# Kernel tuning notes

Measured on AMD Instinct MI355X. Metric: run time of the kernel, lower is better.

Reference implementation:

```python
import math
import jax, jax.numpy as jnp
from jax import lax
import numpy as np

D_MODEL = 1024
BATCH = 16
SEQ = 4096
DEPTH = 2
DEC_BATCH = 1
DEC_SEQ = 16384

HEAD_DIM = 64
H_NA = 4
H_DIL = 6
H_GDN = 6
W_NA = H_NA * HEAD_DIM
W_DIL = H_DIL * HEAD_DIM
W_GDN = H_GDN * HEAD_DIM
GRID_W = 64
NA_KH = 8
NA_KW = 16
NA_QB = 16
NA_BAND = 32
DIL_PATTERN = ((128, 1), (512, 4), (2048, 16))
DIL_HPG = H_DIL // len(DIL_PATTERN)
BAND_Q = 64
ROPE_THETA = 10000.0
GDN_CHUNK = 64
CONV_K = 5
N_EXPERTS = 16
D_EXPERT = 2048
EC_FACTOR = 2
N_BRANCH = 3
D_IN = 3 * W_NA + 3 * W_DIL + 4 * W_GDN + 4 * H_GDN + N_BRANCH * D_MODEL
DN_ALPHA = (2 * DEPTH) ** 0.25
DN_BETA = (8 * DEPTH) ** -0.25
LN_EPS = 1e-5
NORM_EPS = 1e-6


def layer_norm(x, g, b):
    xf = x.astype(jnp.float32)
    mu = jnp.mean(xf, axis=-1, keepdims=True)
    var = jnp.mean(jnp.square(xf - mu), axis=-1, keepdims=True)
    return ((xf - mu) * lax.rsqrt(var + LN_EPS) * g + b).astype(x.dtype)


def rope(x, pos):
    half = x.shape[-1] // 2
    inv = ROPE_THETA ** (-jnp.arange(half, dtype=jnp.float32) / half)
    ang = pos.astype(jnp.float32)[:, None] * inv[None, :]
    cos, sin = jnp.cos(ang)[:, None, :], jnp.sin(ang)[:, None, :]
    x1, x2 = x[..., :half], x[..., half:]
    return jnp.concatenate([x1 * cos - x2 * sin, x1 * sin + x2 * cos], axis=-1)


def neighbourhood_attention(q, k, v, rpb):
    b, s, h, dh = q.shape
    rows = s // GRID_W
    kh = min(NA_KH, rows)
    n_cb = GRID_W // NA_QB
    r = jnp.arange(rows)
    row_idx = jnp.clip(r - kh // 2, 0, rows - kh)[:, None] + jnp.arange(kh)[None, :]
    band_start = jnp.clip(jnp.arange(n_cb) * NA_QB - (NA_BAND - NA_QB) // 2, 0, GRID_W - NA_BAND)
    col_idx = band_start[:, None] + jnp.arange(NA_BAND)[None, :]
    qc = jnp.arange(n_cb)[:, None] * NA_QB + jnp.arange(NA_QB)[None, :]
    win_start = jnp.clip(qc - NA_KW // 2, 0, GRID_W - NA_KW)
    kcol = col_idx[:, None, :]
    col_ok = (kcol >= win_start[:, :, None]) & (kcol < win_start[:, :, None] + NA_KW)
    dr = row_idx - r[:, None] + (NA_KH - 1)
    dc = jnp.clip(kcol - qc[:, :, None], -(NA_KW - 1), NA_KW - 1) + (NA_KW - 1)
    bias = rpb[:, dr[:, None, None, :, None], dc[None, :, :, None, :]]
    qg = q.astype(jnp.float32).reshape(b, rows, n_cb, NA_QB, h, dh) * dh ** -0.5
    kg = k.astype(jnp.float32).reshape(b, rows, GRID_W, h, dh)
    vg = v.astype(jnp.float32).reshape(b, rows, GRID_W, h, dh)
    gi_r, gi_c = row_idx[:, None, :, None], col_idx[None, :, None, :]
    kn = kg[:, gi_r, gi_c]
    vn = vg[:, gi_r, gi_c]
    sc = jnp.einsum('brjqhd,brjiwhd->bhrjqiw', qg, kn) + bias
    sc = jnp.where(col_ok[:, :, None, :], sc, -jnp.inf)
    p = jax.nn.softmax(sc, axis=(-2, -1))
    o = jnp.einsum('bhrjqiw,brjiwhd->brjqhd', p, vn)
    return o.reshape(b, s, h * dh)


def banded_attention(q, k, v, half):
    n, L, h, dh = q.shape
    qb = min(BAND_Q, L)
    nb = -(-L // qb)
    Lp = nb * qb
    width = qb + 2 * half
    qp = jnp.pad(q.astype(jnp.float32), ((0, 0), (0, Lp - L), (0, 0), (0, 0))).reshape(n, nb, qb, h, dh)
    pad_kv = ((0, 0), (half, Lp - L + half), (0, 0), (0, 0))
    kp = jnp.pad(k.astype(jnp.float32), pad_kv)
    vp = jnp.pad(v.astype(jnp.float32), pad_kv)
    starts = jnp.arange(nb) * qb
    kidx = starts[:, None] + jnp.arange(width)[None, :]
    kb = kp[:, kidx]
    vb = vp[:, kidx]
    qpos = starts[:, None] + jnp.arange(qb)[None, :]
    kpos = (kidx - half)[:, None, :]
    valid = (jnp.abs(qpos[:, :, None] - kpos) <= half) & (kpos >= 0) & (kpos < L)
    sc = jnp.einsum('nbqhd,nbkhd->nhbqk', qp, kb) * dh ** -0.5
    sc = jnp.where(valid, sc, -jnp.inf)
    m = jnp.max(sc, axis=-1, keepdims=True)
    p = jnp.exp(sc - m)
    den = jnp.sum(p, axis=-1)
    den_t = jnp.moveaxis(den, 1, -1)
    o = jnp.einsum('nhbqk,nbkhd->nbqhd', p, vb) / den_t[..., None]
    o = o.reshape(n, Lp, h, dh)[:, :L]
    m_t = jnp.moveaxis(m[..., 0], 1, -1).reshape(n, Lp, h)[:, :L]
    return o, m_t, den_t.reshape(n, Lp, h)[:, :L]


def dilated_attention(q, k, v):
    b, s, h, dh = q.shape
    outs, maxes, dens = [], [], []
    for g, (win, dil) in enumerate(DIL_PATTERN):
        lo, hi = g * DIL_HPG, (g + 1) * DIL_HPG
        half = win // (2 * dil)
        L = s // dil

        def to_classes(t):
            t = t[:, :, lo:hi].reshape(b, L, dil, DIL_HPG, dh)
            return jnp.swapaxes(t, 1, 2).reshape(b * dil, L, DIL_HPG, dh)

        def from_classes(t):
            rest = t.shape[2:]
            return jnp.swapaxes(t.reshape(b, dil, L, *rest), 1, 2).reshape(b, s, *rest)

        o, m, den = banded_attention(to_classes(q), to_classes(k), to_classes(v), half)
        outs.append(from_classes(o))
        maxes.append(from_classes(m))
        dens.append(from_classes(den))
    o = jnp.stack(outs)
    m = jnp.stack(maxes)
    den = jnp.stack(dens)
    wgt = den * jnp.exp(m - jnp.max(m, axis=0))
    o = jnp.sum(wgt[..., None] * o, axis=0) / jnp.sum(wgt, axis=0)[..., None]
    return o.reshape(b, s, DIL_HPG * dh)


def centred_depthwise_conv(x, w):
    c = x.shape[-1]
    return lax.conv_general_dilated(x, w[:, None, :].astype(x.dtype), window_strides=(1,),
                                    padding=[(CONV_K // 2, CONV_K // 2)],
                                    dimension_numbers=('NWC', 'WIO', 'NWC'), feature_group_count=c)


def l2_normalize(x):
    return x * lax.rsqrt(jnp.sum(jnp.square(x), axis=-1, keepdims=True) + NORM_EPS)


def gated_delta_chunked(q, k, v, beta, g):
    b, s, h, dk = q.shape
    c = GDN_CHUNK
    n = s // c

    def chunks(t):
        return jnp.moveaxis(t.reshape(b, n, c, h, -1), 3, 1)

    q = chunks(q) * dk ** -0.5
    k = chunks(k)
    v = chunks(v)
    beta = jnp.moveaxis(beta.reshape(b, n, c, h), 3, 1)
    gc = jnp.cumsum(jnp.moveaxis(g.reshape(b, n, c, h), 3, 1), axis=-1)
    incl = jnp.tril(jnp.ones((c, c), bool))
    strict = jnp.tril(jnp.ones((c, c), bool), -1)
    diff = gc[..., :, None] - gc[..., None, :]
    decay = jnp.where(incl, jnp.exp(jnp.where(incl, diff, 0.0)), 0.0)
    kb = k * beta[..., None]
    a_mat = jnp.where(strict, jnp.einsum('bhnid,bhnjd->bhnij', kb, k) * decay, 0.0)
    eye = jnp.eye(c, dtype=a_mat.dtype)
    t_mat = lax.linalg.triangular_solve(a_mat + eye, jnp.broadcast_to(eye, a_mat.shape),
                                        left_side=True, lower=True, unit_diagonal=True)
    w = jnp.einsum('bhnij,bhnjd->bhnid', t_mat, kb * jnp.exp(gc)[..., None])
    u = jnp.einsum('bhnij,bhnjd->bhnid', t_mat, v * beta[..., None])
    intra = jnp.where(incl, jnp.einsum('bhnid,bhnjd->bhnij', q, k) * decay, 0.0)
    q_dec = q * jnp.exp(gc)[..., None]
    k_dec = k * jnp.exp(gc[..., -1:] - gc)[..., None]
    g_last = jnp.exp(gc[..., -1])

    def step(state, inp):
        q_i, k_i, u_i, w_i, intra_i, gl_i = inp
        v_new = u_i - jnp.einsum('bhcd,bhde->bhce', w_i, state)
        o_i = jnp.einsum('bhcd,bhde->bhce', q_i, state) + jnp.einsum('bhij,bhje->bhie', intra_i, v_new)
        state = state * gl_i[..., None, None] + jnp.einsum('bhcd,bhce->bhde', k_i, v_new)
        return state, o_i

    xs = tuple(jnp.moveaxis(t, 2, 0) for t in (q_dec, k_dec, u, w, intra, g_last))
    state0 = jnp.zeros((b, h, dk, v.shape[-1]), q.dtype)
    _, o = lax.scan(step, state0, xs)
    o = jnp.moveaxis(jnp.moveaxis(o, 0, 2), 1, 3)
    return o.reshape(b, s, h, -1)


def gdn_branch(q, k, v, z, b_logit, a_logit, conv_w, a_log, dt_bias, norm_w):
    b, s, _ = q.shape
    qkv = jax.nn.silu(centred_depthwise_conv(jnp.concatenate([q, k, v], axis=-1), conv_w)).astype(jnp.float32)
    q, k, v = jnp.split(qkv, 3, axis=-1)
    q = l2_normalize(q.reshape(b, s, H_GDN, HEAD_DIM))
    k = l2_normalize(k.reshape(b, s, H_GDN, HEAD_DIM))
    v = v.reshape(b, s, H_GDN, HEAD_DIM)
    beta = jax.nn.sigmoid(b_logit.astype(jnp.float32)).reshape(b, s, 2, H_GDN)
    g = -jnp.exp(a_log) * jax.nn.softplus(a_logit.astype(jnp.float32).reshape(b, s, 2, H_GDN) + dt_bias)
    o_fwd = gated_delta_chunked(q, k, v, beta[:, :, 0], g[:, :, 0])
    rev = lambda t: jnp.flip(t, axis=1)
    o_bwd = rev(gated_delta_chunked(rev(q), rev(k), rev(v), rev(beta[:, :, 1]), rev(g[:, :, 1])))
    o = o_fwd + o_bwd
    o = o * lax.rsqrt(jnp.mean(jnp.square(o), axis=-1, keepdims=True) + NORM_EPS) * norm_w
    return o.reshape(b, s, W_GDN) * jax.nn.silu(z.astype(jnp.float32))


def token_mixer(x, w_in, na_rpb, conv_w, a_log, dt_bias, gdn_norm_w, w_br_na, w_br_dil, w_br_gdn, w_out):
    b, s, _ = x.shape
    proj = jnp.einsum('bsd,de->bse', x, w_in)
    sizes = (W_NA,) * 3 + (W_DIL,) * 3 + (W_GDN,) * 4 + (2 * H_GDN, 2 * H_GDN, N_BRANCH * D_MODEL)
    offsets = [int(o) for o in np.cumsum(sizes)[:-1]]
    qa, ka, va, qd, kd, vd, qc, kc, vc, zc, bc, ac, gates = jnp.split(proj, offsets, axis=-1)
    heads = lambda t, h: t.reshape(b, s, h, HEAD_DIM)
    o_na = neighbourhood_attention(heads(qa, H_NA), heads(ka, H_NA), heads(va, H_NA), na_rpb)
    pos = jnp.arange(s)
    o_dil = dilated_attention(rope(heads(qd, H_DIL).astype(jnp.float32), pos),
                              rope(heads(kd, H_DIL).astype(jnp.float32), pos), heads(vd, H_DIL))
    o_gdn = gdn_branch(qc, kc, vc, zc, bc, ac, conv_w, a_log, dt_bias, gdn_norm_w)
    gate = jax.nn.sigmoid(gates.astype(jnp.float32)).reshape(b, s, N_BRANCH, D_MODEL)
    br_na = jnp.einsum('bsw,wd->bsd', o_na.astype(x.dtype), w_br_na)
    br_dil = jnp.einsum('bsw,wd->bsd', o_dil.astype(x.dtype), w_br_dil)
    br_gdn = jnp.einsum('bsw,wd->bsd', o_gdn.astype(x.dtype), w_br_gdn)
    merged = gate[:, :, 0] * br_na + gate[:, :, 1] * br_dil + gate[:, :, 2] * br_gdn
    return jnp.einsum('bsd,de->bse', merged.astype(x.dtype), w_out)


def expert_choice_ffn(x, w_router, w_up, w_gate, w_down):
    b, s, d = x.shape
    n = b * s
    t = x.reshape(n, d)
# ... rest of the reference not shown
```

## Files before the change

### kernel.hip

```cpp
#include <hip/hip_runtime.h>
#include <stdint.h>
#include <stdio.h>

#define LAS __attribute__((address_space(3)))
#define DI __device__ __forceinline__
typedef unsigned short bf16_t;
typedef short bf16x8 __attribute__((ext_vector_type(8)));
typedef float f32x4 __attribute__((ext_vector_type(4)));
typedef float f32x2 __attribute__((ext_vector_type(2)));
typedef float f32x16 __attribute__((ext_vector_type(16)));
typedef unsigned u32x4 __attribute__((ext_vector_type(4)));
typedef unsigned u32x2 __attribute__((ext_vector_type(2)));
typedef __bf16 bf16x2v __attribute__((ext_vector_type(2)));

#ifndef MK_N_LAUNCHES
#define MK_N_LAUNCHES 1
#endif

constexpr int D = 1024, T_ALL = 81920, T_P = 65536, T_S = 16384, SLABMAX = 32768, NSLAB = 3;
constexpr int DIN = 6552, NPROJ = 6656;
constexpr int C_GATE = 0, C_QA = 3072, C_KA = 3328, C_VA = 3584, C_QD = 3840, C_KD = 4224, C_VD = 4608, C_QC = 4992, C_KC = 5376, C_VC = 5760, C_ZC = 6144;
constexpr int NE = 16, DE = 2048, CAP_P = 8192, CAP_S = 2048, CAP = CAP_P + CAP_S;
constexpr float ALPHA = 1.41421356237f, LN_EPS = 1e-5f, NORM_EPS = 1e-6f;
constexpr size_t MiB = 1u << 20;
// ... 694 lines not shown
#pragma unroll
    for (int nt = 0; nt < 2; ++nt) { float mx = -1e30f;
#pragma unroll
        for (int mt = 0; mt < 2; ++mt)
#pragma unroll
            for (int g = 0; g < 16; ++g) mx = fmaxf(mx, acc[mt][nt][g]);
        mx = fmaxf(mx, __shfl_xor(mx, 32));
        const float mn = fmaxf(m[nt], mx), sc = __expf(m[nt] - mn); float sm = 0.f;
#pragma unroll
        for (int mt = 0; mt < 2; ++mt)
#pragma unroll
            for (int g = 0; g < 16; ++g) { const float pz = __expf(acc[mt][nt][g] - mn); acc[mt][nt][g] = pz; sm += pz; }
        sm += __shfl_xor(sm, 32);
        l[nt] = l[nt] * sc + sm; m[nt] = mn;
#pragma unroll
        for (int g = 0; g < 16; ++g) { o[0][nt][g] *= sc; o[1][nt][g] *= sc; } }
}
template <class F> DI void store_o_rows(LAS bf16_t* T, const f32x16 (&o)[2][2], const float (&scale)[2], int lane, F rowp) {
    const int r = lane & 31, hh = lane >> 5;
#pragma unroll
    for (int mo = 0; mo < 2; ++mo)
#pragma unroll
        for (int nt = 0; nt < 2; ++nt)
#pragma unroll
            for (int g = 0; g < 4; ++g) { u32x2 w; w.x = pk2(o[mo][nt][4 * g] * scale[nt], o[mo][nt][4 * g + 1] * scale[nt]); w.y = pk2(o[mo][nt][4 * g + 2] * scale[nt], o[mo][nt][4 * g + 3] * scale[nt]);
                *(LAS u32x2*)(T + (32 * nt + r) * TLD + 32 * mo + 8 * g + 4 * hh) = w; }
    asm volatile("s_waitcnt lgkmcnt(0)" ::: "memory");
#pragma unroll
    for (int it = 0; it < 8; ++it) { const int id = it * 64 + lane, q = id >> 3, part = id & 7; *(u32x4*)(rowp(q) + 8 * part) = *(const LAS u32x4*)(T + q * TLD + 8 * part); }
    asm volatile("s_waitcnt lgkmcnt(0)" ::: "memory");
}
DI void na_wave_unit(KArgs args, LAS unsigned char* L, const Ctx& c, int u, int lane, int wave) {
    const int l = c.layer, head = u & 3, gr = u >> 2, rows = c.seqlen >> 6, seq = gr / rows, r = gr % rows;
    int rs = r - 4; rs = rs < 0 ? 0 : (rs > rows - 8 ? rows - 8 : rs);
    const bf16_t* PROJ = BIGP(bf16_t, B_PROJ);
    const size_t tq0 = (size_t)seq * c.seqlen + (size_t)r * 64;
    LAS bf16_t* Vt = (LAS bf16_t*)(L + wave * WAREA);
    LAS float* BIAS = (LAS float*)(L + wave * WAREA + 9216);
    const int rr = lane & 31, hh = lane >> 5;
#pragma unroll
    for (int w = 0; w < 4; ++w) { const int idx = w * 64 + lane, kw = idx >> 5, dc = idx & 31;
        if (dc < 31) BIAS[idx] = args->in[3][(((size_t)l * 4 + head) * 15 + (rs + kw - r + 7)) * 31 + dc]; }
    bf16x8 qf[2][4];
#pragma unroll
    for (int nt = 0; nt < 2; ++nt)
#pragma unroll
        for (int ks = 0; ks < 4; ++ks) qf[nt][ks] = *(const bf16x8*)(PROJ + (tq0 + 32 * nt + rr) * NPROJ + C_QA + 64 * head + 16 * ks + 8 * hh);
    f32x16 o[2][2]; o[0][0] = zero16(); o[0][1] = zero16(); o[1][0] = zero16(); o[1][1] = zero16();
    float m[2] = {-1e30f, -1e30f}, ls[2] = {0.f, 0.f};
    for (int w = 0; w < 8; ++w) {
        const size_t tk0 = (size_t)seq * c.seqlen + (size_t)(rs + w) * 64;
        asm volatile("s_waitcnt lgkmcnt(0)" ::: "memory");
        stage_vt(Vt, lane, [&](int key) { return PROJ + (tk0 + key) * NPROJ + C_VA + 64 * head; });
        f32x16 acc[2][2]; acc[0][0] = zero16(); acc[0][1] = zero16(); acc[1][0] = zero16(); acc[1][1] = zero16();
#pragma unroll
        for (int mt = 0; mt < 2; ++mt)
#pragma unroll
            for (int ks = 0; ks < 4; ++ks) { const bf16x8 kf = *(const bf16x8*)(PROJ + (tk0 + 32 * mt + rr) * NPROJ + C_KA + 64 * head + 16 * ks + 8 * hh);
                acc[mt][0] = MFMA32(kf, qf[0][ks], acc[mt][0]); acc[mt][1] = MFMA32(kf, qf[1][ks], acc[mt][1]); }
        asm volatile("s_waitcnt lgkmcnt(0)" ::: "memory");
        const LAS float* brow = BIAS + w * 32;
#pragma unroll
        for (int nt = 0; nt < 2; ++nt) { const int qc = 32 * nt + rr; int ws = qc - 8; ws = ws < 0 ? 0 : (ws > 48 ? 48 : ws);
#pragma unroll
            for (int mt = 0; mt < 2; ++mt)
#pragma unroll
                for (int g = 0; g < 16; ++g) { const int kc = 32 * mt + crow(g, hh); const bool ok = (kc >= ws) && (kc < ws + 16);
                    acc[mt][nt][g] = ok ? acc[mt][nt][g] * 0.125f + brow[ok ? (kc - qc + 15) : 0] : -1e30f; } }
        osm_update(acc, o, m, ls);
        pv_accum(acc, o, Vt, lane);
    }
    asm volatile("s_waitcnt lgkmcnt(0)" ::: "memory");
    const float sc[2] = {frcp(ls[0]), frcp(ls[1])};
    store_o_rows(Vt, o, sc, lane, [&](int q) { return BIGP(bf16_t, B_ONA) + (tq0 + q) * 768 + 64 * head; });
}
DI void rope_frag4(bf16x8 (&f)[4], const float* cs, int hh) {
#pragma unroll
    for (int ks = 0; ks < 2; ++ks) { const float* cp = cs + 16 * ks + 8 * hh;
        const f32x4 c0 = *(const f32x4*)cp, c1 = *(const f32x4*)(cp + 4), s0 = *(const f32x4*)(cp + 32), s1 = *(const f32x4*)(cp + 36);
        const u32x4 a = __builtin_bit_cast(u32x4, f[ks]), b = __builtin_bit_cast(u32x4, f[ks + 2]); u32x4 ra, rb;
#pragma unroll
        for (int j = 0; j < 4; ++j) { const float cl = (j < 2) ? c0[2 * j] : c1[2 * j - 4], ch = (j < 2) ? c0[2 * j + 1] : c1[2 * j - 3];
            const float sl = (j < 2) ? s0[2 * j] : s1[2 * j - 4], sh = (j < 2) ? s0[2 * j + 1] : s1[2 * j - 3];
            const float x1l = bflo(a[j]), x1h = bfhi(a[j]), x2l = bflo(b[j]), x2h = bfhi(b[j]);
            ra[j] = pk2(x1l * cl - x2l * sl, x1h * ch - x2h * sh); rb[j] = pk2(x1l * sl + x2l * cl, x1h * sh + x2h * ch); }
        f[ks] = __builtin_bit_cast(bf16x8, ra); f[ks + 2] = __builtin_bit_cast(bf16x8, rb); }
}
DI void dil_wave_unit(KArgs args, LAS unsigned char* L, const Ctx& c, int u, int lane, int wave) {
    const int hd = u & 1, uu = u >> 1, upg = c.stok >> 6, g = uu / upg, v = uu % upg, ups = c.seqlen >> 6, seq = v / ups, wq = v % ups;
    const int dsh = 2 * g, dd = 1 << dsh, nb = ups >> dsh, cls = wq / nb, jb = wq % nb, head = 2 * g + hd;
    const bf16_t* PROJ = BIGP(bf16_t, B_PROJ); const float* CS = WSP(float, WS_CS);
    const size_t sb = (size_t)seq * c.seqlen;
    const int rr = lane & 31, hh = lane >> 5;
    LAS bf16_t* Vt = (LAS bf16_t*)(L + wave * WAREA);
    bf16x8 qf[2][4];
#pragma unroll
    for (int nt = 0; nt < 2; ++nt) { const int pos = cls + dd * (64 * jb + 32 * nt + rr);
#pragma unroll
        for (int ks = 0; ks < 4; ++ks) qf[nt][ks] = *(const bf16x8*)(PROJ + (sb + pos) * NPROJ + C_QD + 64 * head + 16 * ks + 8 * hh);
        rope_frag4(qf[nt], CS + (size_t)pos * 64, hh); }
    f32x16 o[2][2]; o[0][0] = zero16(); o[0][1] = zero16(); o[1][0] = zero16(); o[1][1] = zero16();
    float m[2] = {-1e30f, -1e30f}, ls[2] = {0.f, 0.f};
    for (int kt = 0; kt < 3; ++kt) { const int kj = jb - 1 + kt;
        if (kj < 0 || kj >= nb) continue;
        asm volatile("s_waitcnt lgkmcnt(0)" ::: "memory");
        stage_vt(Vt, lane, [&](int key) { return PROJ + (sb + cls + (size_t)dd * (64 * kj + key)) * NPROJ + C_VD + 64 * head; });
        f32x16 acc[2][2]; acc[0][0] = zero16(); acc[0][1] = zero16(); acc[1][0] = zero16(); acc[1][1] = zero16();
#pragma unroll
        for (int mt = 0; mt < 2; ++mt) { const int pos = cls + dd * (64 * kj + 32 * mt + rr); bf16x8 kf[4];
#pragma unroll
            for (int ks = 0; ks < 4; ++ks) kf[ks] = *(const bf16x8*)(PROJ + (sb + pos) * NPROJ + C_KD + 64 * head + 16 * ks + 8 * hh);
            rope_frag4(kf, CS + (size_t)pos * 64, hh);
#pragma unroll
            for (int ks = 0; ks < 4; ++ks) { acc[mt][0] = MFMA32(kf[ks], qf[0][ks], acc[mt][0]); acc[mt][1] = MFMA32(kf[ks], qf[1][ks], acc[mt][1]); } }
#pragma unroll
        for (int nt = 0; nt < 2; ++nt) { const int qc = 32 * nt + rr;
#pragma unroll
            for (int mt = 0; mt < 2; ++mt)
#pragma unroll
                for (int gg = 0; gg < 16; ++gg) { const int kc = 32 * mt + crow(gg, hh); const bool ok = (kt == 1) || (kt == 0 ? (kc >= qc) : (kc <= qc));
                    acc[mt][nt][gg] = ok ? acc[mt][nt][gg] * 0.125f : -1e30f; } }
        osm_update(acc, o, m, ls);
        pv_accum(acc, o, Vt, lane);
    }
    asm volatile("s_waitcnt lgkmcnt(0)" ::: "memory");
    bf16_t* DP = BIGP(bf16_t, B_DILP); float* DM = BIGP(float, B_DILM);
    const float one[2] = {1.f, 1.f};
    store_o_rows(Vt, o, one, lane, [&](int q) { return DP + ((((size_t)g * SLABMAX + sb + cls + (size_t)dd * (64 * jb + q)) * 2 + hd)) * 64; });
    if (hh == 0) {
#pragma unroll
        for (int nt = 0; nt < 2; ++nt) { const size_t base = (((size_t)g * SLABMAX + sb + cls + (size_t)dd * (64 * jb + 32 * nt + rr)) * 2 + hd); DM[base * 2] = m[nt]; DM[base * 2 + 1] = ls[nt]; } }
}

DI void phase_mix_a(KArgs args, LAS unsigned char* L, const Ctx& c) {
    const int N_PREP = (c.stok >> 6) * 6;
    for (int u = c.bid; u < N_PREP; u += c.G) gdn_prep_pair(args, L, c, u);
}
DI void attn_wave_units(KArgs args, LAS unsigned char* L, const Ctx& c) {
    int tid = c.tid; asm volatile("" : "+v"(tid)); const int lane = tid & 63, wave = __builtin_amdgcn_readfirstlane(tid >> 6);
    const int nch_ = c.stok >> 6, N_NA = nch_ * 4, N_DIL = nch_ * 6;
    unsigned* q = (unsigned*)(c.ws + WS_CTL) + 32768 + 128 * (c.layer * 4 + c.slab);
    for (;;) { unsigned u = 0; if (lane == 0) u = __hip_atomic_fetch_add(q, 1u, __ATOMIC_RELAXED, __HIP_MEMORY_SCOPE_AGENT);
        u = (unsigned)__builtin_amdgcn_readfirstlane((int)u); if (u >= (unsigned)N_NA) break; na_wave_unit(args, L, c, (int)u, lane, wave); }
    int tid2 = c.tid; asm volatile("" : "+v"(tid2)); const int lane2 = tid2 & 63, wave2 = __builtin_amdgcn_readfirstlane(tid2 >> 6);
    for (;;) { unsigned u = 0; if (lane2 == 0) u = __hip_atomic_fetch_add(q + 64, 1u, __ATOMIC_RELAXED, __HIP_MEMORY_SCOPE_AGENT);
        u = (unsigned)__builtin_amdgcn_readfirstlane((int)u); if (u >= (unsigned)N_DIL) break; dil_wave_unit(args, L, c, (int)u, lane2, wave2); }
}

DI void phase_select(KArgs args, LAS unsigned char* L, const Ctx& c, int inst);
DI void phase_scan(KArgs args, LAS unsigned char* L, const Ctx& c) {
    if (c.slab == NSLAB - 1 && c.bid >= 24 && c.bid < 40) { phase_select(args, L, c, c.bid - 24); return; }
    const int nwu = c.nseq * 24, wu = c.bid;
    if (wu < nwu && c.wave == 0) {
        const int lane = c.lane, rr = lane & 31, hh = lane >> 5;
        const int chain = wu >> 1, nt = wu & 1, seq = chain / 12, rem = chain % 12, head = rem >> 1, dir = rem & 1;
        const int nch = c.seqlen >> 6, gch0 = seq * nch;
        unsigned char* GS = BIGP(unsigned char, B_GSCR);
        f32x16 S[2]; S[0] = zero16(); S[1] = zero16();
        bf16x8 A[2][2][4]; u32x4 cm[2][2][2]; float gl[2];
        const long gstep = (long)(dir ? -1 : 1) * 12 * GSTRIDE;
        const unsigned char* Gp = GS + (size_t)(((gch0 + (dir ? nch - 1 : 0)) * 6 + head) * 2 + dir) * GSTRIDE;
        unsigned char* Gs = (unsigned char*)Gp;
#define SCAN_LOAD(B) do { _Pragma("unroll") for (int mt = 0; mt < 2; ++mt) { _Pragma("unroll") for (int ks = 0; ks < 4; ++ks) A[B][mt][ks] = *(const bf16x8*)(Gp + (size_t)((mt * 4 + ks) * 64 + lane) * 16); \
            const u32x4* cp = (const u32x4*)(Gp + 8192 + (size_t)((nt * 2 + mt) * 64 + lane) * 32); cm[B][mt][0] = cp[0]; cm[B][mt][1] = cp[1]; } gl[B] = *(const float*)(Gp + 40960); } while (0)
#define SCAN_STEP(B) do { { bf16_t* St = (bf16_t*)(Gs + 32768) + (size_t)(32 * nt + rr) * 64 + 4 * hh; \
            _Pragma("unroll") for (int mt = 0; mt < 2; ++mt) _Pragma("unroll") for (int g = 0; g < 4; ++g) { u32x2 w; w.x = pk2(S[mt][4 * g], S[mt][4 * g + 1]); w.y = pk2(S[mt][4 * g + 2], S[mt][4 * g + 3]); *(u32x2*)(St + 32 * mt + 8 * g) = w; } } \
            const bf16x8 b0 = pack8<0>(S[0]), b1 = pack8<1>(S[0]), b2 = pack8<0>(S[1]), b3 = pack8<1>(S[1]); f32x16 nw[2]; \
            _Pragma("unroll") for (int mt = 0; mt < 2; ++mt) { \
                _Pragma("unroll") for (int g = 0; g < 8; ++g) { const unsigned wv = (g < 4) ? cm[B][mt][0][g] : cm[B][mt][1][g - 4]; nw[mt][2 * g] = gl[B] * S[mt][2 * g] + bflo(wv); nw[mt][2 * g + 1] = gl[B] * S[mt][2 * g + 1] + bfhi(wv); } \
                nw[mt] = MFMA32(A[B][mt][0], b0, nw[mt]); nw[mt] = MFMA32(A[B][mt][1], b1, nw[mt]); nw[mt] = MFMA32(A[B][mt][2], b2, nw[mt]); nw[mt] = MFMA32(A[B][mt][3], b3, nw[mt]); } \
            S[0] = nw[0]; S[1] = nw[1]; Gs += gstep; } while (0)
        SCAN_LOAD(0); Gp += gstep; SCAN_LOAD(1); Gp += gstep;
        for (int step = 0; step < nch; step += 2) {
            const bool more = step + 2 < nch;
            if (!more) Gp -= 2 * gstep;
            SCAN_STEP(0); SCAN_LOAD(0); Gp += gstep;
            SCAN_STEP(1); SCAN_LOAD(1); Gp += gstep;
        }
#undef SCAN_LOAD
#undef SCAN_STEP
    }
    attn_wave_units(args, L, c);
}

DI void dil_merge(const Ctx& c) {
    { const bf16_t* DP = BIGP(bf16_t, B_DILP); const float* DM = BIGP(float, B_DILM); bf16_t* OD = BIGP(bf16_t, B_ONA) + 256;
        for (int it = c.bid * 512 + c.tid; it < c.stok * 32; it += c.G * 512) { const int tok = it >> 5, part = it & 31;
            u32x4 w = {0u, 0u, 0u, 0u};
            if (part < 16) { const int hd = part >> 3, p = part & 7; float m[3], dn[3];
#pragma unroll
                for (int g = 0; g < 3; ++g) { const size_t b = (((size_t)g * SLABMAX + tok) * 2 + hd); m[g] = DM[b * 2]; dn[g] = DM[b * 2 + 1]; }
                const float M = fmaxf(m[0], fmaxf(m[1], m[2])); float num[8], den = 0.f;
#pragma unroll
                for (int j = 0; j < 8; ++j) num[j] = 0.f;
#pragma unroll
                for (int g = 0; g < 3; ++g) { const float f = __expf(m[g] - M); den += f * dn[g]; const u32x4 a = *(const u32x4*)(DP + (((size_t)g * SLABMAX + tok) * 2 + hd) * 64 + 8 * p);
                    num[0] += f * bflo(a[0]); num[1] += f * bfhi(a[0]); num[2] += f * bflo(a[1]); num[3] += f * bfhi(a[1]); num[4] += f * bflo(a[2]); num[5] += f * bfhi(a[2]); num[6] += f * bflo(a[3]); num[7] += f * bfhi(a[3]); }
                const float inv = frcp(den);
                w.x = pk2(num[0] * inv, num[1] * inv); w.y = pk2(num[2] * inv, num[3] * inv); w.z = pk2(num[4] * inv, num[5] * inv); w.w = pk2(num[6] * inv, num[7] * inv); }
            if (part < 16) *(u32x4*)(OD + (size_t)tok * 768 + 8 * part) = w; } }
}

DI void phase_gdn_out(KArgs args, LAS unsigned char* L, const Ctx& c) {
    dil_merge(c);
    const int lane = c.lane, wave = c.wave, tid = c.tid, l = c.layer;
    const bf16_t* PROJ = BIGP(bf16_t, B_PROJ); unsigned char* GS = BIGP(unsigned char, B_GSCR); bf16_t* OG = BIGP(bf16_t, B_ONA) + 384;
    LAS float* OF = (LAS float*)L;
    for (int u = c.bid; u < (c.stok >> 6) * 6; u += c.G) { const int gch = u / 6, head = u % 6;
        { const int dir = wave >> 2, mt = (wave >> 1) & 1, nt = wave & 1, rr = lane & 31, hh = lane >> 5;
            const unsigned char* G = GS + (size_t)((gch * 6 + head) * 2 + dir) * GSTRIDE;
            const bf16_t* Qe = (const bf16_t*)(G + 16384); const bf16_t* Oct = (const bf16_t*)(G + 24576); const bf16_t* St = (const bf16_t*)(G + 32768);
            f32x16 acc = zero16();
#pragma unroll
            for (int ks = 0; ks < 4; ++ks) { const bf16x8 a = *(const bf16x8*)(Qe + (size_t)((mt * 4 + ks) * 64 + lane) * 8);
                const bf16_t* sp = St + (32 * nt + rr) * 64 + 32 * (ks >> 1) + 16 * (ks & 1) + 4 * hh; const u32x2 lo = *(const u32x2*)sp, hi = *(const u32x2*)(sp + 8);
                u32x4 bw; bw.x = lo.x; bw.y = lo.y; bw.z = hi.x; bw.w = hi.y; acc = MFMA32(a, __builtin_bit_cast(bf16x8, bw), acc); }
            const int e = 32 * nt + rr;
#pragma unroll
            for (int g = 0; g < 4; ++g) { const u32x2 w = *(const u32x2*)(Oct + e * 64 + 32 * mt + 8 * g + 4 * hh);
                const float v0 = acc[4 * g] + bflo(w.x), v1 = acc[4 * g + 1] + bfhi(w.x), v2 = acc[4 * g + 2] + bflo(w.y), v3 = acc[4 * g + 3] + bfhi(w.y);
                const int i0 = 32 * mt + 8 * g + 4 * hh;
#pragma unroll
                for (int j = 0; j < 4; ++j) { const int ii = i0 + j, tl = dir ? 63 - ii : ii; OF[(dir * 64 + tl) * 68 + e] = (j == 0) ? v0 : (j == 1) ? v1 : (j == 2) ? v2 : v3; } } }
        __syncthreads();
        { const int i = tid >> 3, p = tid & 7; const size_t tok = (size_t)gch * 64 + i;
            const LAS float* a = OF + i * 68 + 8 * p; const LAS float* b = OF + (64 + i) * 68 + 8 * p;
            float ov[8]; float ss = 0.f;
#pragma unroll
            for (int j = 0; j < 8; ++j) { ov[j] = a[j] + b[j]; ss += ov[j] * ov[j]; }
            ss += __shfl_xor(ss, 1); ss += __shfl_xor(ss, 2); ss += __shfl_xor(ss, 4);
            const float rs = frsq(ss * (1.0f / 64.0f) + NORM_EPS);
            const u32x4 zw = *(const u32x4*)(PROJ + tok * NPROJ + C_ZC + 64 * head + 8 * p);
            const float* nw = args->in[7] + l * 64 + 8 * p;
            float r[8];
#pragma unroll
            for (int j = 0; j < 4; ++j) { r[2 * j] = ov[2 * j] * rs * nw[2 * j] * siluf_(bflo(zw[j])); r[2 * j + 1] = ov[2 * j + 1] * rs * nw[2 * j + 1] * siluf_(bfhi(zw[j])); }
            u32x4 w; w.x = pk2(r[0], r[1]); w.y = pk2(r[2], r[3]); w.z = pk2(r[4], r[5]); w.w = pk2(r[6], r[7]);
            *(u32x4*)(OG + tok * 768 + 64 * head + 8 * p) = w; }
        __syncthreads();
    }
}

DI void phase_ln1(KArgs args, LAS unsigned char* L, const Ctx& c) {
    const int lane = c.lane, l = c.layer;
    LAS float* WR = (LAS float*)L;
    { const float* wr = args->in[14] + (size_t)l * D * 16;
        for (int i = c.tid; i < D * 16; i += 512) { const int col = i >> 4, e = i & 15, j = col >> 8, ln = (col >> 2) & 63, q = col & 3; WR[((j * 4 + q) * 64 + ln) * 20 + e] = wr[i]; } }
    __syncthreads();
    const float* g1 = args->in[12] + l * D; const float* b1 = args->in[13] + l * D;
    f32x4 gv[4], bv[4];
#pragma unroll
    for (int j = 0; j < 4; ++j) { gv[j] = *(const f32x4*)(g1 + 4 * lane + 256 * j); bv[j] = *(const f32x4*)(b1 + 4 * lane + 256 * j); }
    float* AFF = WSP(float, WS_AFF); int* SLOT = WSP(int, WS_SLOT); bf16_t* XB = WSP(bf16_t, WS_XB);
    f32x4 nv[4];
    { const int rl0 = c.bid * 8 + c.wave; if (rl0 < c.stok) { const float* hp = c.out + ((size_t)c.sbase + rl0) * D;
#pragma unroll
        for (int j = 0; j < 4; ++j) nv[j] = *(const f32x4*)(hp + 4 * lane + 256 * j); } }
    for (int rl = c.bid * 8 + c.wave; rl < c.stok; rl += c.G * 8) { const size_t tok = (size_t)c.sbase + rl;
        float* hr = c.out + tok * D; f32x4 v[4]; float s = 0.f;
#pragma unroll
        for (int j = 0; j < 4; ++j) { v[j] = nv[j]; s += (v[j][0] + v[j][1]) + (v[j][2] + v[j][3]); }
        if (rl + c.G * 8 < c.stok) { const float* hp = hr + (size_t)c.G * 8 * D;
#pragma unroll
            for (int j = 0; j < 4; ++j) nv[j] = *(const f32x4*)(hp + 4 * lane + 256 * j); }
        const float mean = wave_sum(s) * (1.0f / D); float s2 = 0.f;
#pragma unroll
        for (int j = 0; j < 4; ++j) { v[j] = v[j] - mean; s2 += (v[j][0] * v[j][0] + v[j][1] * v[j][1]) + (v[j][2] * v[j][2] + v[j][3] * v[j][3]); }
        const float rstd = frsq(wave_sum(s2) * (1.0f / D) + LN_EPS);
        float lg[16];
#pragma unroll
        for (int e = 0; e < 16; ++e) lg[e] = 0.f;
#pragma unroll
        for (int j = 0; j < 4; ++j) { v[j] = v[j] * rstd * gv[j] + bv[j];
            if (!c.dry) { *(f32x4*)(hr + 4 * lane + 256 * j) = v[j];
            u32x2 w; w.x = pk2(v[j][0], v[j][1]); w.y = pk2(v[j][2], v[j][3]); *(u32x2*)(XB + tok * D + 4 * lane + 256 * j) = w; }
#pragma unroll
            for (int q = 0; q < 4; ++q) { const LAS float* wp = WR + ((j * 4 + q) * 64 + lane) * 20; const float xv = v[j][q];
#pragma unroll
                for (int e4 = 0; e4 < 4; ++e4) { const f32x4 w4 = *(const LAS f32x4*)(wp + 4 * e4); lg[4 * e4] += xv * w4[0]; lg[4 * e4 + 1] += xv * w4[1]; lg[4 * e4 + 2] += xv * w4[2]; lg[4 * e4 + 3] += xv * w4[3]; } }
            asm volatile("" ::: "memory"); }
        float mx = -1e30f;
#pragma unroll
        for (int e = 0; e < 16; ++e) { lg[e] = wave_sum(lg[e]); mx = fmaxf(mx, lg[e]); }
        float den = 0.f;
#pragma unroll
        for (int e = 0; e < 16; ++e) { lg[e] = expf(lg[e] - mx); den += lg[e]; }
        float mine = 0.f;
#pragma unroll
        for (int e = 0; e < 16; ++e) mine = (lane == e) ? lg[e] : mine;
        if (lane < 16 && !c.dry) { AFF[(size_t)lane * T_ALL + tok] = mine / den; SLOT[tok * 16 + lane] = -1; }
    }
}
DI void phase_ln2(KArgs args, LAS unsigned char* L, const Ctx& c) {
    const int lane = c.lane, l = c.layer;
    const float* g2 = args->in[18] + l * D; const float* b2 = args->in[19] + l * D;
    f32x4 gv[4], bv[4];
#pragma unroll
    for (int j = 0; j < 4; ++j) { gv[j] = *(const f32x4*)(g2 + 4 * lane + 256 * j); bv[j] = *(const f32x4*)(b2 + 4 * lane + 256 * j); }
    const int* SLOT = WSP(int, WS_SLOT); bf16_t* XB = WSP(bf16_t, WS_XB);
    f32x4 nv[4]; int nsv = -1;
    { const int t0 = c.bid * 8 + c.wave; if (t0 < T_ALL) { const float* xp = c.out + (size_t)t0 * D; nsv = SLOT[(size_t)t0 * 16 + (lane & 15)];
#pragma unroll
        for (int j = 0; j < 4; ++j) nv[j] = *(const f32x4*)(xp + 4 * lane + 256 * j); } }
    for (int t = c.bid * 8 + c.wave; t < T_ALL; t += c.G * 8) { const size_t tok = (size_t)t;
        float* xr = c.out + tok * D; f32x4 v[4];
#pragma unroll
        for (int j = 0; j < 4; ++j) v[j] = nv[j] * ALPHA;
        const int sv = nsv;
        if (t + c.G * 8 < T_ALL) { const float* xp = xr + (size_t)c.G * 8 * D; nsv = SLOT[(tok + c.G * 8) * 16 + (lane & 15)];
#pragma unroll
            for (int j = 0; j < 4; ++j) nv[j] = *(const f32x4*)(xp + 4 * lane + 256 * j); }
#pragma unroll
        for (int e = 0; e < 16; ++e) { const int s = __builtin_amdgcn_readlane(sv, e);
            if (s >= 0) { const bf16_t* yr = BIGP(bf16_t, (e < 8 ? B_XY0 : B_XY1)) + ((size_t)(e & 7) * CAP + s) * D;
#pragma unroll
                for (int j = 0; j < 4; ++j) { const u32x2 w = *(const u32x2*)(yr + 4 * lane + 256 * j); v[j][0] += bflo(w.x); v[j][1] += bfhi(w.x); v[j][2] += bflo(w.y); v[j][3] += bfhi(w.y); } } }
        float s = 0.f;
#pragma unroll
        for (int j = 0; j < 4; ++j) s += (v[j][0] + v[j][1]) + (v[j][2] + v[j][3]);
        const float mean = wave_sum(s) * (1.0f / D); float s2 = 0.f;
#pragma unroll
        for (int j = 0; j < 4; ++j) { v[j] = v[j] - mean; s2 += (v[j][0] * v[j][0] + v[j][1] * v[j][1]) + (v[j][2] * v[j][2] + v[j][3] * v[j][3]); }
        const float rstd = frsq(wave_sum(s2) * (1.0f / D) + LN_EPS);
#pragma unroll
        for (int j = 0; j < 4; ++j) { v[j] = v[j] * rstd * gv[j] + bv[j];
            if (!c.dry) { *(f32x4*)(xr + 4 * lane + 256 * j) = v[j];
            u32x2 w; w.x = pk2(v[j][0], v[j][1]); w.y = pk2(v[j][2], v[j][3]); *(u32x2*)(XB + tok * D + 4 * lane + 256 * j) = w;
            *(unsigned*)(WSP(unsigned char, WS_XB8) + tok * D + 4 * lane + 256 * j) = pk4_fp8(v[j][0], v[j][1], v[j][2], v[j][3]); } }
    }
}

DI int block_excl_scan(int v, LAS int* tmp, int tid, int& total) {
    const int lane = tid & 63, wave = tid >> 6; int x = v;
#pragma unroll
    for (int o = 1; o < 64; o <<= 1) { const int y = __shfl_up(x, o); if (lane >= o) x += y; }
    __syncthreads();
    if (lane == 63) tmp[wave] = x;
    __syncthreads();
    int base = 0, tot = 0;
#pragma unroll
    for (int w = 0; w < 8; ++w) { const int tw = tmp[w]; if (w < wave) base += tw; tot += tw; }
    total = tot;
    return base + x - v;
}
DI void phase_select(KArgs args, LAS unsigned char* L, const Ctx& c, int inst) {
    if (inst < 0 || inst >= 32) return;
    const int tid = c.tid, grp = inst >> 4, e = inst & 15;
    const int n = grp ? T_S : T_P, t0 = grp ? T_P : 0, C = n >> 3, slot0 = grp ? CAP_P : 0;
    const unsigned* v = (const unsigned*)(WSP(float, WS_AFF) + (size_t)e * T_ALL + t0);
    LAS unsigned* hist = (LAS unsigned*)L; LAS int* sh = (LAS int*)(L + 1024); LAS int* tmp = (LAS int*)(L + 1024 + 64);
    unsigned prefix = 0u; int kk = C;
    for (int pass = 0; pass < 4; ++pass) { const int shift = 24 - 8 * pass; const unsigned mhi = pass == 0 ? 0u : (0xFFFFFFFFu << (shift + 8));
        if (tid < 256) hist[tid] = 0u;
        __syncthreads();
        for (int i = tid * 4; i < n; i += 512 * 16) {
            u32x4 x4[4];
#pragma unroll
            for (int k = 0; k < 4; ++k) x4[k] = *(const u32x4*)(v + i + k * 2048);
#pragma unroll
            for (int k = 0; k < 4; ++k)
#pragma unroll
                for (int j = 0; j < 4; ++j) { const unsigned x = x4[k][j]; if ((x & mhi) == prefix) __hip_atomic_fetch_add(&hist[(x >> shift) & 255u], 1u, __ATOMIC_RELAXED, __HIP_MEMORY_SCOPE_WORKGROUP); } }
        __syncthreads();
        if (tid == 0) { int cum = 0, sel = 0; for (int b = 255; b >= 0; --b) { const int h = (int)hist[b]; if (cum + h >= kk) { sel = b; break; } cum += h; } sh[0] = sel; sh[1] = kk - cum; }
        __syncthreads();
        prefix |= ((unsigned)sh[0]) << shift; kk = sh[1];
        __syncthreads();
    }
    const unsigned thr = prefix;
    const int per = n >> 9, i0 = tid * per;
    int ngt = 0, ntie = 0;
    for (int i = 0; i < per; i += 4) { const u32x4 x = *(const u32x4*)(v + i0 + i);
#pragma unroll
        for (int j = 0; j < 4; ++j) { ngt += (x[j] > thr); ntie += (x[j] == thr); } }
    int tot;
    const int tie_base = block_excl_scan(ntie, tmp, tid, tot);
    int take = kk - tie_base; take = take < 0 ? 0 : (take > ntie ? ntie : take);
    int pos = block_excl_scan(ngt + take, tmp, tid, tot);
    int* IDX = WSP(int, WS_IDX) + e * CAP + slot0;
    int tr = 0;
    for (int i = 0; i < per; i += 4) { const u32x4 x = *(const u32x4*)(v + i0 + i);
#pragma unroll
        for (int j = 0; j < 4; ++j) { bool s = x[j] > thr; if (x[j] == thr) { s = tr < take; ++tr; } if (s) { IDX[pos] = t0 + i0 + i + j; ++pos; } } }
}
DI void phase_gather(KArgs args, LAS unsigned char* L, const Ctx& c) {
    const int lane = c.lane; const int* IDX = WSP(int, WS_IDX); const bf16_t* XB = WSP(bf16_t, WS_XB);
    float* GATEV = WSP(float, WS_GATEV); int* SLOT = WSP(int, WS_SLOT); const float* AFF = WSP(float, WS_AFF);
    for (int row0 = (c.bid * 8 + c.wave) * 4; row0 < NE * CAP; row0 += c.G * 8 * 4) {
        const int e = row0 / CAP, s0 = row0 % CAP; int t[4]; u32x4 a[4], b[4];
#pragma unroll
        for (int k = 0; k < 4; ++k) t[k] = IDX[row0 + k];
#pragma unroll
        for (int k = 0; k < 4; ++k) { const u32x4* src = (const u32x4*)(XB + (size_t)t[k] * D) + 2 * lane; a[k] = src[0]; b[k] = src[1]; }
        u32x4* dst = (u32x4*)(BIGP(unsigned char, (e < 8 ? B_XY0 : B_XY1)) + ((size_t)(e & 7) * CAP + s0) * D);
#pragma unroll
        for (int k = 0; k < 4; ++k) { u32x4 w;
            w.x = pk4_fp8(bflo(a[k].x), bfhi(a[k].x), bflo(a[k].y), bfhi(a[k].y)); w.y = pk4_fp8(bflo(a[k].z), bfhi(a[k].z), bflo(a[k].w), bfhi(a[k].w));
            w.z = pk4_fp8(bflo(b[k].x), bfhi(b[k].x), bflo(b[k].y), bfhi(b[k].y)); w.w = pk4_fp8(bflo(b[k].z), bfhi(b[k].z), bflo(b[k].w), bfhi(b[k].w));
            dst[k * 64 + lane] = w; }
        if (lane < 4) { const int tt = (lane == 0) ? t[0] : (lane == 1) ? t[1] : (lane == 2) ? t[2] : t[3]; SLOT[(size_t)tt * 16 + e] = s0 + lane; GATEV[row0 + lane] = AFF[(size_t)e * T_ALL + tt]; } }
}

__global__ void __launch_bounds__(512, 2) fwd_kernel(Args args) {
    extern __shared__ __attribute__((aligned(16))) unsigned char lds_raw[];
    LAS unsigned char* L = (LAS unsigned char*)lds_raw;
    Ctx c;
    c.out = args.out; c.ws = args.ws;
    c.tid = threadIdx.x; c.lane = c.tid & 63; c.wave = __builtin_amdgcn_readfirstlane(c.tid >> 6); c.G = gridDim.x; c.bid = blockIdx.x;
    c.layer = 0; c.slab = 0; c.nseq = 8; c.seqlen = 4096; c.stok = 32768; c.sbase = 0; c.dry = 0;
    const int lo = args.ph_lo, hi = args.ph_hi;
    volatile LAS unsigned* MISC = (volatile LAS unsigned*)(L + LDS_MISC);
    if (c.tid < 4) MISC[c.tid] = 0u;
    __syncthreads();
    XcdBarrier bar; bar.bar = (unsigned*)(c.ws + WS_CTL) + 1024; bar.x = 0; bar.st = MISC;
    if (hi - lo > 1) bar = xcd_barrier_post((unsigned*)(c.ws + WS_CTL) + 1024, MISC);
    int pc = 0;
#ifndef PHMASK
#define PHMASK 0xFFFF
#endif
#define PHON(k) (((PHMASK) >> (k)) & 1)
#ifndef REPMASK
#define REPMASK 0x0
#endif
#define PH_BEGIN(k) if (PHON(k) && pc >= lo && pc < hi) { { int tz = threadIdx.x; asm volatile("" : "+v"(tz)); c.tid = tz; c.lane = tz & 63; c.wave = __builtin_amdgcn_readfirstlane(tz >> 6); } KArgs ka = kargs(); c.ws = ka->ws; c.out = ka->out; { int b_ = blockIdx.x, g_ = gridDim.x; asm volatile("" : "+s"(b_), "+s"(g_)); c.bid = b_; c.G = g_; } for (int rep_ = 0; rep_ < (((REPMASK) >> (k)) & 1) + 1; ++rep_) { if (rep_) __syncthreads(); c.dry = (rep_ + 1 < (((REPMASK) >> (k)) & 1) + 1);
#ifndef BARREP
#define BARREP 0
#endif
#define PH_END   } if (pc + 1 < hi) { xcd_barrier(bar); if (BARREP) { xcd_barrier(bar); xcd_barrier(bar); } } else { asm volatile("s_waitcnt vmcnt(0)" ::: "memory"); __syncthreads(); } } ++pc;

    for (int layer = 0; layer < 2; ++layer) {
        c.layer = layer;
        PH_BEGIN(0) phase_weights(ka, L, c); PH_END
        for (int slab = 0; slab < NSLAB; ++slab) {
            c.slab = slab; c.nseq = slab < 2 ? 8 : 1; c.seqlen = slab < 2 ? 4096 : 16384; c.stok = slab < 2 ? 32768 : 16384; c.sbase = slab * 32768; const int stok = c.stok; const size_t sbase = (size_t)c.sbase;
            PH_BEGIN(1) {
                { pg8::Gemm g{WSP(bf16_t, WS_XB) + sbase * D, WSP(bf16_t, WS_WIN), stok, 3584, D}; pg8::StaticOrder S; S.init(stok, 3584, c.G, c.bid);
                  pg8::EpiInProj E{BIGP(bf16_t, B_PROJ), BIGP(float, B_BA)};
                  pg8::gemm_phase<pg8::EpiInProj, pg8::StaticOrder>(L, g, S, E); }
                { pg8::Gemm g{(const bf16_t*)(WSP(unsigned char, WS_XB8) + sbase * D), (const bf16_t*)WSP(unsigned char, WS_WG8), stok, 3072, D / 2}; pg8::StaticOrder S; S.init(stok, 3072, c.G, c.bid);
                  pg8::EpiGates E{BIGP(bf16_t, B_PROJ)};
                  pg8::gemm_phase<pg8::EpiGates, pg8::StaticOrder>(L, g, S, E); } } PH_END
            PH_BEGIN(2) phase_mix_a(ka, L, c); PH_END
            PH_BEGIN(3) phase_scan(ka, L, c); PH_END
            PH_BEGIN(4) phase_gdn_out(ka, L, c); PH_END
            PH_BEGIN(5) {
                pg8::StaticOrder S; S.init(stok, D, c.G, c.bid);
                pg8::Gemm g{BIGP(bf16_t, B_ONA), WSP(bf16_t, WS_WBR), stok, D, 768}; pg8::EpiGateCat E{BIGP(bf16_t, B_PROJ), BIGP(bf16_t, B_MERGED)};
                pg8::gemm_phase<pg8::EpiGateCat, pg8::StaticOrder>(L, g, S, E); } PH_END
            PH_BEGIN(6) {
                const float* xr = layer == 0 ? (slab < 2 ? ka->in[0] + sbase * D : ka->in[1]) : c.out + sbase * D;
                pg8::Gemm g{BIGP(bf16_t, B_MERGED), WSP(bf16_t, WS_WOUT), stok, D, D}; pg8::StaticOrder S; S.init(stok, D, c.G, c.bid);
                pg8::EpiRes E{xr, c.out + sbase * D};
                pg8::gemm_phase<pg8::EpiRes, pg8::StaticOrder>(L, g, S, E); } PH_END
#ifndef LN1PROBE
#define LN1PROBE 0
#endif
            PH_BEGIN(7) if (LN1PROBE) { c.dry = 1; phase_ln1(ka, L, c); __syncthreads(); c.dry = 0; } phase_ln1(ka, L, c); PH_END
        }
        PH_BEGIN(8) phase_select(ka, L, c, c.bid < 16 ? 16 + c.bid : -1); PH_END
        PH_BEGIN(9) phase_gather(ka, L, c); PH_END
        for (int half = 0; half < 2; ++half) {
            PH_BEGIN(10) {
                pg8::Gemm g{BIGP(bf16_t, half ? B_XY1 : B_XY0), (const bf16_t*)(WSP(unsigned char, WS_WGU) + (size_t)half * 8 * 4096 * D), 8 * CAP, 8 * 4096, D / 2}; pg8::MoeOrder S; S.init(8, CAP / 256, 16, c.G, c.bid);
                pg8::EpiSwiglu E{BIGP(unsigned char, B_HID)};
                pg8::gemm_phase<pg8::EpiSwiglu, pg8::MoeOrder>(L, g, S, E); } PH_END
            PH_BEGIN(11) {
                pg8::Gemm g{BIGP(bf16_t, B_HID), (const bf16_t*)(WSP(unsigned char, WS_WD) + (size_t)half * 8 * D * DE), 8 * CAP, 8 * D, DE / 2}; pg8::MoeOrder S; S.init(8, CAP / 256, 4, c.G, c.bid);
                pg8::EpiDown E{BIGP(bf16_t, half ? B_XY1 : B_XY0), WSP(float, WS_GATEV) + (size_t)half * 8 * CAP};
                pg8::gemm_phase<pg8::EpiDown, pg8::MoeOrder>(L, g, S, E); } PH_END
        }
        PH_BEGIN(12) phase_ln2(ka, L, c); PH_END
    }
#undef PH_BEGIN
#undef PH_END
}

constexpr int N_PHASES = 2 * (1 + NSLAB * 7 + 2 + 4 + 1);

extern "C" void kernel_launch(void* const* d_in, const int* in_sizes, int n_in, void* d_out, int out_size, void* d_ws, size_t ws_size, hipStream_t stream) {
    static int grid = 0;
    if (grid == 0) {
        if (n_in != 20 || ws_size < WS_END) { fprintf(stderr, "kernel_launch: unexpected n_in %d or ws_size %zu (< %zu)\n", n_in, ws_size, (size_t)WS_END); grid = -1; return; }
        int dev = 0, cus = 0, per_cu = 0;
        if (hipGetDevice(&dev) != hipSuccess || hipDeviceGetAttribute(&cus, hipDeviceAttributeMultiprocessorCount, dev) != hipSuccess) { grid = -1; return; }
        if (hipFuncSetAttribute((const void*)fwd_kernel, hipFuncAttributeMaxDynamicSharedMemorySize, LDS_BYTES) != hipSuccess) { fprintf(stderr, "kernel_launch: hipFuncSetAttribute failed\n"); grid = -1; return; }
        if (hipOccupancyMaxActiveBlocksPerMultiprocessor(&per_cu, (const void*)fwd_kernel, 512, LDS_BYTES) != hipSuccess || per_cu < 1) fprintf(stderr, "kernel_launch: occupancy query says %d\n", per_cu);
        (void)hipGetLastError();
        grid = cus;
    }
    if (grid < 0) return;
    (void)hipMemsetAsync((char*)d_ws + WS_CTL, 0, 1 * MiB, stream);
    Args a{};
    for (int i = 0; i < 20; ++i) a.in[i] = (const float*)d_in[i];
    a.out = (float*)d_out; a.ws = (unsigned char*)d_ws;
#if MK_N_LAUNCHES == 1
    a.ph_lo = 0; a.ph_hi = N_PHASES;
    hipLaunchKernelGGL(fwd_kernel, dim3(grid), dim3(512), LDS_BYTES, stream, a);
#else
    for (int p = 0; p < N_PHASES; ++p) { a.ph_lo = p; a.ph_hi = p + 1; hipLaunchKernelGGL(fwd_kernel, dim3(grid), dim3(512), LDS_BYTES, stream, a); }
#endif
}
```

Before: 9.717 ms.

## Stream GDN scan chunks via async LDS ring and parallelize radix select

```diff
diff --git a/kernel.hip b/kernel.hip
--- a/kernel.hip
+++ b/kernel.hip
@@ -870,31 +870,45 @@
     if (c.slab == NSLAB - 1 && c.bid >= 24 && c.bid < 40) { phase_select(args, L, c, c.bid - 24); return; }
     const int nwu = c.nseq * 24, wu = c.bid;
     if (wu < nwu && c.wave == 0) {
-        const int lane = c.lane, rr = lane & 31, hh = lane >> 5;
+        const int lane = c.lane;
         const int chain = wu >> 1, nt = wu & 1, seq = chain / 12, rem = chain % 12, head = rem >> 1, dir = rem & 1;
         const int nch = c.seqlen >> 6, gch0 = seq * nch;
         unsigned char* GS = BIGP(unsigned char, B_GSCR);
         f32x16 S[2]; S[0] = zero16(); S[1] = zero16();
-        bf16x8 A[2][2][4]; u32x4 cm[2][2][2]; float gl[2];
+        bf16x8 A[2][2][4]; u32x4 cm[2][2][2];
         const long gstep = (long)(dir ? -1 : 1) * 12 * GSTRIDE;
-        const unsigned char* Gp = GS + (size_t)(((gch0 + (dir ? nch - 1 : 0)) * 6 + head) * 2 + dir) * GSTRIDE;
-        unsigned char* Gs = (unsigned char*)Gp;
-#define SCAN_LOAD(B) do { _Pragma("unroll") for (int mt = 0; mt < 2; ++mt) { _Pragma("unroll") for (int ks = 0; ks < 4; ++ks) A[B][mt][ks] = *(const bf16x8*)(Gp + (size_t)((mt * 4 + ks) * 64 + lane) * 16); \
-            const u32x4* cp = (const u32x4*)(Gp + 8192 + (size_t)((nt * 2 + mt) * 64 + lane) * 32); cm[B][mt][0] = cp[0]; cm[B][mt][1] = cp[1]; } gl[B] = *(const float*)(Gp + 40960); } while (0)
-#define SCAN_STEP(B) do { { bf16_t* St = (bf16_t*)(Gs + 32768) + (size_t)(32 * nt + rr) * 64 + 4 * hh; \
-            _Pragma("unroll") for (int mt = 0; mt < 2; ++mt) _Pragma("unroll") for (int g = 0; g < 4; ++g) { u32x2 w; w.x = pk2(S[mt][4 * g], S[mt][4 * g + 1]); w.y = pk2(S[mt][4 * g + 2], S[mt][4 * g + 3]); *(u32x2*)(St + 32 * mt + 8 * g) = w; } } \
-            const bf16x8 b0 = pack8<0>(S[0]), b1 = pack8<1>(S[0]), b2 = pack8<0>(S[1]), b3 = pack8<1>(S[1]); f32x16 nw[2]; \
+        const unsigned char* G0 = GS + (size_t)(((gch0 + (dir ? nch - 1 : 0)) * 6 + head) * 2 + dir) * GSTRIDE;
+        unsigned char* Gs = (unsigned char*)G0;
+        float glv[4];
+#pragma unroll
+        for (int q = 0; q < 4; ++q) { const int sq = q * 64 + lane; glv[q] = *(const float*)(G0 + (long)(sq < nch ? sq : nch - 1) * gstep + 40960); }
+        LAS unsigned char* RING = L + 81920;
+        int dslot = 0, rslot = 0, dstage = 0;
+#define SCAN_DMA() do { const unsigned char* gp = G0 + (long)(dstage < nch ? dstage : nch - 1) * gstep; LAS unsigned char* sl = RING + dslot * 12288; \
+            _Pragma("unroll") for (int j = 0; j < 8; ++j) __builtin_amdgcn_global_load_lds((const unsigned*)(gp + (size_t)(j * 64 + lane) * 16), (LAS unsigned*)(sl + j * 1024), 16, 0, 0); \
+            _Pragma("unroll") for (int j = 0; j < 4; ++j) __builtin_amdgcn_global_load_lds((const unsigned*)(gp + 8192 + (size_t)((nt * 2 + (j >> 1)) * 64 + lane) * 32 + (j & 1) * 16), (LAS unsigned*)(sl + 8192 + j * 1024), 16, 0, 0); \
+            ++dstage; dslot = dslot == 4 ? 0 : dslot + 1; } while (0)
+#define SCAN_LOAD(B) do { const LAS unsigned char* sl = RING + rslot * 12288 + lane * 16; \
+            _Pragma("unroll") for (int mt = 0; mt < 2; ++mt) { _Pragma("unroll") for (int ks = 0; ks < 4; ++ks) A[B][mt][ks] = *(const LAS bf16x8*)(sl + (mt * 4 + ks) * 1024); \
+                cm[B][mt][0] = *(const LAS u32x4*)(sl + 8192 + (mt * 2) * 1024); cm[B][mt][1] = *(const LAS u32x4*)(sl + 8192 + (mt * 2 + 1) * 1024); } \
+            rslot = rslot == 4 ? 0 : rslot + 1; } while (0)
+#define SCAN_STEP(B, st) do { const bf16x8 b0 = pack8<0>(S[0]), b1 = pack8<1>(S[0]), b2 = pack8<0>(S[1]), b3 = pack8<1>(S[1]); f32x16 nw[2]; \
+            { bf16x8* St = (bf16x8*)(Gs + 32768) + (nt * 4) * 64 + lane; St[0] = b0; St[64] = b1; St[128] = b2; St[192] = b3; }     \
+            const int sq_ = (st) >> 6; const float gsel = sq_ == 0 ? glv[0] : (sq_ == 1 ? glv[1] : (sq_ == 2 ? glv[2] : glv[3])); \
+            const float glc = __builtin_bit_cast(float, __builtin_amdgcn_readlane(__builtin_bit_cast(int, gsel), (st) & 63)); \
             _Pragma("unroll") for (int mt = 0; mt < 2; ++mt) { \
-                _Pragma("unroll") for (int g = 0; g < 8; ++g) { const unsigned wv = (g < 4) ? cm[B][mt][0][g] : cm[B][mt][1][g - 4]; nw[mt][2 * g] = gl[B] * S[mt][2 * g] + bflo(wv); nw[mt][2 * g + 1] = gl[B] * S[mt][2 * g + 1] + bfhi(wv); } \
+                _Pragma("unroll") for (int g = 0; g < 8; ++g) { const unsigned wv = (g < 4) ? cm[B][mt][0][g] : cm[B][mt][1][g - 4]; nw[mt][2 * g] = glc * S[mt][2 * g] + bflo(wv); nw[mt][2 * g + 1] = glc * S[mt][2 * g + 1] + bfhi(wv); } \
                 nw[mt] = MFMA32(A[B][mt][0], b0, nw[mt]); nw[mt] = MFMA32(A[B][mt][1], b1, nw[mt]); nw[mt] = MFMA32(A[B][mt][2], b2, nw[mt]); nw[mt] = MFMA32(A[B][mt][3], b3, nw[mt]); } \
             S[0] = nw[0]; S[1] = nw[1]; Gs += gstep; } while (0)
-        SCAN_LOAD(0); Gp += gstep; SCAN_LOAD(1); Gp += gstep;
+        SCAN_DMA(); SCAN_DMA(); SCAN_DMA(); SCAN_DMA(); SCAN_DMA();
+        asm volatile("s_waitcnt vmcnt(48)" ::: "memory"); SCAN_LOAD(0);
+        asm volatile("s_waitcnt vmcnt(36)" ::: "memory"); SCAN_LOAD(1);
         for (int step = 0; step < nch; step += 2) {
-            const bool more = step + 2 < nch;
-            if (!more) Gp -= 2 * gstep;
-            SCAN_STEP(0); SCAN_LOAD(0); Gp += gstep;
-            SCAN_STEP(1); SCAN_LOAD(1); Gp += gstep;
+            SCAN_STEP(0, step);     asm volatile("s_waitcnt vmcnt(24)" ::: "memory"); SCAN_LOAD(0); SCAN_DMA();
+            SCAN_STEP(1, step + 1); asm volatile("s_waitcnt vmcnt(24)" ::: "memory"); SCAN_LOAD(1); SCAN_DMA();
         }
+        asm volatile("s_waitcnt vmcnt(0)" ::: "memory");
+#undef SCAN_DMA
 #undef SCAN_LOAD
 #undef SCAN_STEP
     }
@@ -931,8 +945,7 @@
             f32x16 acc = zero16();
 #pragma unroll
             for (int ks = 0; ks < 4; ++ks) { const bf16x8 a = *(const bf16x8*)(Qe + (size_t)((mt * 4 + ks) * 64 + lane) * 8);
-                const bf16_t* sp = St + (32 * nt + rr) * 64 + 32 * (ks >> 1) + 16 * (ks & 1) + 4 * hh; const u32x2 lo = *(const u32x2*)sp, hi = *(const u32x2*)(sp + 8);
-                u32x4 bw; bw.x = lo.x; bw.y = lo.y; bw.z = hi.x; bw.w = hi.y; acc = MFMA32(a, __builtin_bit_cast(bf16x8, bw), acc); }
+                const bf16x8 bw = *((const bf16x8*)St + (nt * 4 + ks) * 64 + lane); acc = MFMA32(a, bw, acc); }
             const int e = 32 * nt + rr;
 #pragma unroll
             for (int g = 0; g < 4; ++g) { const u32x2 w = *(const u32x2*)(Oct + e * 64 + 32 * mt + 8 * g + 4 * hh);
@@ -1066,10 +1079,12 @@
     const int tid = c.tid, grp = inst >> 4, e = inst & 15;
     const int n = grp ? T_S : T_P, t0 = grp ? T_P : 0, C = n >> 3, slot0 = grp ? CAP_P : 0;
     const unsigned* v = (const unsigned*)(WSP(float, WS_AFF) + (size_t)e * T_ALL + t0);
-    LAS unsigned* hist = (LAS unsigned*)L; LAS int* sh = (LAS int*)(L + 1024); LAS int* tmp = (LAS int*)(L + 1024 + 64);
+    LAS unsigned* hist = (LAS unsigned*)L; LAS int* sh = (LAS int*)(L + 8192); LAS int* tmp = (LAS int*)(L + 8192 + 64);
     unsigned prefix = 0u; int kk = C;
-    for (int pass = 0; pass < 4; ++pass) { const int shift = 24 - 8 * pass; const unsigned mhi = pass == 0 ? 0u : (0xFFFFFFFFu << (shift + 8));
-        if (tid < 256) hist[tid] = 0u;
+    for (int pass = 0; pass < 3; ++pass) {
+        const int shift = pass == 0 ? 21 : (pass == 1 ? 10 : 0); const unsigned bmask = pass == 2 ? 1023u : 2047u;
+        const unsigned mhi = pass == 0 ? 0u : (pass == 1 ? 0xFFE00000u : 0xFFFFFC00u);
+        *(LAS u32x4*)(hist + 4 * tid) = (u32x4){0u, 0u, 0u, 0u};
         __syncthreads();
         for (int i = tid * 4; i < n; i += 512 * 16) {
             u32x4 x4[4];
@@ -1078,9 +1093,14 @@
 #pragma unroll
             for (int k = 0; k < 4; ++k)
 #pragma unroll
-                for (int j = 0; j < 4; ++j) { const unsigned x = x4[k][j]; if ((x & mhi) == prefix) __hip_atomic_fetch_add(&hist[(x >> shift) & 255u], 1u, __ATOMIC_RELAXED, __HIP_MEMORY_SCOPE_WORKGROUP); } }
+                for (int j = 0; j < 4; ++j) { const unsigned x = x4[k][j]; if ((x & mhi) == prefix) __hip_atomic_fetch_add(&hist[(x >> shift) & bmask], 1u, __ATOMIC_RELAXED, __HIP_MEMORY_SCOPE_WORKGROUP); } }
         __syncthreads();
-        if (tid == 0) { int cum = 0, sel = 0; for (int b = 255; b >= 0; --b) { const int h = (int)hist[b]; if (cum + h >= kk) { sel = b; break; } cum += h; } sh[0] = sel; sh[1] = kk - cum; }
+        {
+            const u32x4 hv = *(const LAS u32x4*)(hist + 2044 - 4 * tid); int tot;
+            int cum = block_excl_scan((int)(hv[0] + hv[1] + hv[2] + hv[3]), tmp, tid, tot);
+            const int c1 = cum + (int)hv.w, c2 = c1 + (int)hv.z, c3 = c2 + (int)hv.y, c4 = c3 + (int)hv.x;
+            if (cum < kk && kk <= c4) { const int j = kk <= c1 ? 0 : (kk <= c2 ? 1 : (kk <= c3 ? 2 : 3)); const int cb = kk <= c1 ? cum : (kk <= c2 ? c1 : (kk <= c3 ? c2 : c3));
+                sh[0] = 2047 - 4 * tid - j; sh[1] = kk - cb; } }
         __syncthreads();
         prefix |= ((unsigned)sh[0]) << shift; kk = sh[1];
         __syncthreads();
```

New measurement: 9.441 ms. 2.8% less time.
